# Kernel tuning notes

Hardware: AMD Instinct MI355X
Metric: run time of the kernel (lower is better)

The kernel has to match this reference:

```python
import math
import jax
import jax.numpy as jnp
from jax import lax

D_MODEL = 1024
BATCH = 16
SEQ = 2048
DEPTH = 2

GRID_W = 64
CTX_LEN = 256
EXPAND = 2
D_INNER = EXPAND * D_MODEL
A_HEADS = 8
A_HEAD_DIM = 64
A_V_DIM = 2 * A_HEAD_DIM
A_WIDTH = A_HEADS * A_V_DIM
POOL_WIDTH = D_INNER - A_WIDTH
POOL_WINDOWS = (2, 4, 8, 16)
POOL_GROUP = POOL_WIDTH // len(POOL_WINDOWS)
A_SPLITS = (A_WIDTH, 2 * A_WIDTH, 3 * A_WIDTH, 3 * A_WIDTH + POOL_WIDTH)
A_IN_COLS = 3 * A_WIDTH + POOL_WIDTH + D_INNER
Q_BLOCK = 128
ROPE_THETA = 10000.0
H_ORDER = 2
H_WIDTH = D_INNER
H_IN_COLS = (H_ORDER + 1) * H_WIDTH + D_INNER
SHORT_CONV = 3
FILTER_EMB = 33
FILTER_BANDS = (FILTER_EMB - 1) // 2
FILTER_HIDDEN = 64
DECAY_TARGET = 1e-2
FAST_DECAY_PCT = 0.3
SLOW_DECAY_PCT = 1.5
RMS_EPS = 1e-6
SUBLN_EPS = 1e-5
N_EVEN = (DEPTH + 1) // 2
N_ODD = DEPTH // 2


def rmsnorm(x, g, eps=RMS_EPS):
    xf = x.astype(jnp.float32)
    y = xf * lax.rsqrt(jnp.mean(xf * xf, axis=-1, keepdims=True) + eps)
    return (y * g.astype(jnp.float32)).astype(x.dtype)


def _ada(cond, w, b):
    return jnp.split(jax.nn.silu(cond) @ w + b, 3, axis=-1)


def _modulate(x, g, shift, scale):
    return rmsnorm(x, g) * (1 + scale) + shift


def _ctx_read_later(i):
    return any(j % 2 == 0 for j in range(i + 1, DEPTH))


def axial_rope_tables(rows, dtype):
    row = jnp.repeat(jnp.arange(rows), GRID_W).astype(jnp.float32)
    col = jnp.tile(jnp.arange(GRID_W), rows).astype(jnp.float32)
    half = A_HEAD_DIM // 2
    inv = ROPE_THETA ** (-jnp.arange(0, half, 2, dtype=jnp.float32) / half)
    ar, ac = row[:, None] * inv, col[:, None] * inv
    ang = jnp.concatenate([ar, ar, ac, ac], axis=-1)
    return jnp.cos(ang).astype(dtype), jnp.sin(ang).astype(dtype)


def apply_rope(t, cos, sin):
    r1, r2, c1, c2 = jnp.split(t, 4, axis=-1)
    rot = jnp.concatenate([-r2, r1, -c2, c1], axis=-1)
    return t * cos[:, None, :] + rot * sin[:, None, :]


def _split_heads_qk(t, cos=None, sin=None):
    b, n = t.shape[:2]
    t = t.reshape(b, n, 2 * A_HEADS, A_HEAD_DIM)
    if cos is not None:
        t = apply_rope(t, cos, sin)
    return t.reshape(b, n, A_HEADS, 2, A_HEAD_DIM)


def diff_attention(q, k, v, lam):
    s = jnp.einsum('bqhid,bkhid->bhiqk', q, k).astype(jnp.float32) * (A_HEAD_DIM ** -0.5)
    p = jax.nn.softmax(s, axis=-1)
    a = p[:, :, 0] - lam * p[:, :, 1]
    return jnp.einsum('bhqk,bkhe->bqhe', a.astype(v.dtype), v)


def blocked_diff_attention(q, k, v, lam):
    b, n = q.shape[:2]
    nb = n // Q_BLOCK
    qb = q.reshape(b, nb, Q_BLOCK, *q.shape[2:]).swapaxes(0, 1)
    ob = lax.map(lambda qi: diff_attention(qi, k, v, lam), qb)
    return ob.swapaxes(0, 1).reshape(b, n, *ob.shape[3:])


def multiscale_pool(p, pool_w, pool_scale):
    n = p.shape[1]
    pf = p.astype(jnp.float32)
    cs = jnp.concatenate([jnp.zeros_like(pf[:, :1]), jnp.cumsum(pf, axis=1)], axis=1)
    t = jnp.arange(n)
    outs = []
    for gi, win in enumerate(POOL_WINDOWS):
        lo = jnp.clip(t - win // 2, 0, n)
        hi = jnp.clip(t + win - win // 2, 0, n)
        sl = slice(gi * POOL_GROUP, (gi + 1) * POOL_GROUP)
        csg = cs[..., sl]
        mean = (csg[:, hi] - csg[:, lo]) / (hi - lo).astype(jnp.float32)[:, None]
        outs.append(mean - pf[..., sl])
    m = jnp.stack(outs, axis=2).astype(p.dtype)
    y = jnp.einsum('blgc,gcd->blgd', m, pool_w).reshape(p.shape)
    return y * pool_scale


def _diffpool_out(o, p, g, subln_g, pool_w, pool_scale, w_out, lam_init):
    o = rmsnorm(o, subln_g, SUBLN_EPS) * (1.0 - lam_init)
    o = o.reshape(*o.shape[:2], A_WIDTH)
    y = jnp.concatenate([o, multiscale_pool(p, pool_w, pool_scale)], axis=-1)
    return (y * jax.nn.silu(g)) @ w_out


def diffpool_layer(h_lat, h_ctx, cos, sin, w_in, lq1, lk1, lq2, lk2, subln_g, pool_w, pool_scale,
                   w_out, lam_init, update_ctx):
    f32 = jnp.float32
    lam = (jnp.exp(jnp.sum(lq1.astype(f32) * lk1.astype(f32)))
           - jnp.exp(jnp.sum(lq2.astype(f32) * lk2.astype(f32))) + lam_init)
    q, k, v, p, g = jnp.split(h_lat @ w_in, A_SPLITS, axis=-1)
    q = _split_heads_qk(q, cos, sin)
    k = _split_heads_qk(k, cos, sin)
    v = v.reshape(*v.shape[:2], A_HEADS, A_V_DIM)
    if update_ctx:
        q_c, k_c, v_c, p_c, g_c = jnp.split(h_ctx @ w_in, A_SPLITS, axis=-1)
    else:
        k_c, v_c = jnp.split(h_ctx @ w_in[:, A_WIDTH:3 * A_WIDTH], 2, axis=-1)
    k_c = _split_heads_qk(k_c)
    v_c = v_c.reshape(*v_c.shape[:2], A_HEADS, A_V_DIM)
    k_all = jnp.concatenate([k_c, k], axis=1)
    v_all = jnp.concatenate([v_c, v], axis=1)
    o = blocked_diff_attention(q, k_all, v_all, lam)
    y_lat = _diffpool_out(o, p, g, subln_g, pool_w, pool_scale, w_out, lam_init)
    y_ctx = None
    if update_ctx:
        o_c = diff_attention(_split_heads_qk(q_c), k_c, v_c, lam)
        y_ctx = _diffpool_out(o_c, p_c, g_c, subln_g, pool_w, pool_scale, w_out, lam_init)
    return y_lat, y_ctx


def short_conv(u, w, b):
    n = u.shape[1]
    pad = SHORT_CONV // 2
    up = jnp.pad(u, ((0, 0), (pad, SHORT_CONV - 1 - pad), (0, 0)))
    y = b
    for j in range(SHORT_CONV):
        y = y + up[:, j:j + n] * w[j]
    return y


def hyena_filters(n, w0, b0, f0, w1, b1, f1, w2, b2, f2, wout):
    f32 = jnp.float32
    t = jnp.linspace(0.0, 1.0, n, dtype=f32)[:, None]
    w = 2.0 * math.pi * jnp.arange(n, dtype=f32)[:, None] / n
    bands = jnp.linspace(1e-4, FILTER_BANDS - 1, FILTER_BANDS, dtype=f32)[None, :]
    z = jnp.concatenate([t, jnp.cos(bands * w), -jnp.sin(bands * w)], axis=-1)
    h = jnp.sin(f0.astype(f32) * (z @ w0.astype(f32) + b0.astype(f32)))
    h = jnp.sin(f1.astype(f32) * (h @ w1.astype(f32) + b1.astype(f32)))
    h = jnp.sin(f2.astype(f32) * (h @ w2.astype(f32) + b2.astype(f32)))
    h = (h @ wout.astype(f32)).reshape(n, H_ORDER, 2, H_WIDTH)
    max_decay = math.log(DECAY_TARGET) / FAST_DECAY_PCT
    min_decay = math.log(DECAY_TARGET) / SLOW_DECAY_PCT
    deltas = jnp.linspace(min_decay, max_decay, H_WIDTH, dtype=f32)
    decay = jnp.exp(-t * jnp.abs(deltas))
    h = h * decay[:, None, None, :]
    fwd, bwd = h[:, :, 0], h[:, :, 1]
    g = jnp.concatenate([fwd, jnp.zeros_like(fwd[:1]), bwd[1:][::-1]], axis=0)
    return jnp.fft.rfft(g, axis=0)


def long_conv(u, gf, bias):
    n = u.shape[1]
    uf32 = u.astype(jnp.float32)
    uf = jnp.fft.rfft(uf32, n=2 * n, axis=1)
    y = jnp.fft.irfft(uf * gf[None], n=2 * n, axis=1)[:, :n]
    return (y + uf32 * bias.astype(jnp.float32)).astype(u.dtype)


def hyena_mixer(h, w_in, conv_w, conv_b, w0, b0, f0, w1, b1, f1, w2, b2, f2, wout, fbias, w_out):
    proj = h @ w_in
    u = short_conv(proj[..., :(H_ORDER + 1) * H_WIDTH], conv_w, conv_b)
    gate = proj[..., (H_ORDER + 1) * H_WIDTH:]
    v, x1, x2 = jnp.split(u, H_ORDER + 1, axis=-1)
    gf = hyena_filters(h.shape[1], w0, b0, f0, w1, b1, f1, w2, b2, f2, wout)
    z = x1 * long_conv(v, gf[:, 0], fbias[0])
    z = x2 * long_conv(z, gf[:, 1], fbias[1])
    return (z * jax.nn.silu(gate)) @ w_out


def setup_inputs(seed: int = 0) -> dict:
    key = jax.random.key(seed)
    ks = iter(jax.random.split(key, 40))
    nrm = lambda shape, s: jax.random.normal(next(ks), shape, jnp.float32) * s
    D, E, FH = D_MODEL, D_INNER, FILTER_HIDDEN
    return {
        'x': nrm((BATCH, SEQ, D), 1.0),
        'c': nrm((BATCH, D), 1.0),
        'ctx': nrm((BATCH, CTX_LEN, D), 1.0),
        'c_ctx': nrm((D,), 1.0),
        'norm_g': 1.0 + nrm((DEPTH, D), 0.02),
        'ada_w': nrm((DEPTH, D, 3 * D), 0.2 * D ** -0.5),
        'ada_b': nrm((DEPTH, 3 * D), 0.02),
        'final_g': 1.0 + nrm((D,), 0.02),
        'a_w_in': nrm((N_EVEN, D, A_IN_COLS), D ** -0.5),
        'a_lam_q1': nrm((N_EVEN, A_HEAD_DIM), 0.1),
        'a_lam_k1': nrm((N_EVEN, A_HEAD_DIM), 0.1),
        'a_lam_q2': nrm((N_EVEN, A_HEAD_DIM), 0.1),
        'a_lam_k2': nrm((N_EVEN, A_HEAD_DIM), 0.1),
        'a_subln_g': 1.0 + nrm((N_EVEN, A_V_DIM), 0.02),
        'a_pool_w': nrm((N_EVEN, len(POOL_WINDOWS), POOL_GROUP, POOL_GROUP), POOL_GROUP ** -0.5),
        'a_pool_scale': 0.5 + nrm((N_EVEN, POOL_WIDTH), 0.05),
        'a_w_out': nrm((N_EVEN, E, D), E ** -0.5),
        'h_w_in': nrm((N_ODD, D, H_IN_COLS), D ** -0.5),
        'h_conv_w': nrm((N_ODD, SHORT_CONV, (H_ORDER + 1) * H_WIDTH), SHORT_CONV ** -0.5),
        'h_conv_b': nrm((N_ODD, (H_ORDER + 1) * H_WIDTH), 0.02),
        'h_filt_w0': nrm((N_ODD, FILTER_EMB, FH), FILTER_EMB ** -0.5),
        'h_filt_b0': nrm((N_ODD, FH), 0.1),
        'h_filt_f0': 1.0 + nrm((N_ODD, FH), 0.1),
        'h_filt_w1': nrm((N_ODD, FH, FH), FH ** -0.5),
        'h_filt_b1': nrm((N_ODD, FH), 0.1),
        'h_filt_f1': 1.0 + nrm((N_ODD, FH), 0.1),
        'h_filt_w2': nrm((N_ODD, FH, FH), FH ** -0.5),
        'h_filt_b2': nrm((N_ODD, FH), 0.1),
        'h_filt_f2': 1.0 + nrm((N_ODD, FH), 0.1),
        'h_filt_wout': nrm((N_ODD, FH, 2 * H_ORDER * H_WIDTH), 0.02),
        'h_filt_bias': nrm((N_ODD, H_ORDER, H_WIDTH), 0.5),
        'h_w_out': nrm((N_ODD, E, D), E ** -0.5),
    }


def reference(x, c, ctx, c_ctx, norm_g, ada_w, ada_b, final_g, a_w_in, a_lam_q1, a_lam_k1, a_lam_q2,
              a_lam_k2, a_subln_g, a_pool_w, a_pool_scale, a_w_out, h_w_in, h_conv_w, h_conv_b,
# ... rest of the reference not shown
```

## Files before the change

kernel.hip:

```cpp
#include <hip/hip_runtime.h>
#include <hip/hip_cooperative_groups.h>
#include <cstdio>
#include <cstdint>
namespace cg = cooperative_groups;

#define DI __device__ __forceinline__
#define LAS __attribute__((address_space(3)))
typedef unsigned short u16;
typedef short bf16x8 __attribute__((ext_vector_type(8)));
typedef float f32x4 __attribute__((ext_vector_type(4)));
typedef float f32x2 __attribute__((ext_vector_type(2)));
typedef float f32x16 __attribute__((ext_vector_type(16)));
typedef unsigned u32x4 __attribute__((ext_vector_type(4)));
typedef unsigned u32x2 __attribute__((ext_vector_type(2)));
typedef __bf16 bf16x2_t __attribute__((ext_vector_type(2)));

DI unsigned pk2(float lo, float hi) { bf16x2_t v = __builtin_convertvector((f32x2){lo, hi}, bf16x2_t); return __builtin_bit_cast(unsigned, v); }
DI float bflo(unsigned w) { return __uint_as_float(w << 16); }
DI float bfhi(unsigned w) { return __uint_as_float(w & 0xffff0000u); }
DI float bf1(u16 h) { return __uint_as_float(((unsigned)h) << 16); }
DI float silu_f(float v) { return v * __builtin_amdgcn_rcpf(1.f + __builtin_amdgcn_exp2f(-1.4426950408889634f * v)); }
template <int M> DI float swz_xor(float v) { return __int_as_float(__builtin_amdgcn_ds_swizzle(__float_as_int(v), 0x1f | (M << 10))); }
DI float wave_sum(float v) {
  v += swz_xor<1>(v); v += swz_xor<2>(v); v += swz_xor<4>(v); v += swz_xor<8>(v); v += swz_xor<16>(v);
// ... 188 lines not shown
            u16* dst = isq ? Q + ((size_t)(b * 16 + sh) * SEQ + t) * 64 + d : K + ((size_t)(b * 16 + sh) * KALL + CTXL + t) * 64 + d;
            *(u32x4*)dst = pack8(o0, o1);
          }
        }
      if (!isq) {
        const int b = (u.pm * 256) >> 11;
#pragma unroll
        for (int bj = 0; bj < 2; ++bj) { const int sh = ((pn & 3) * 256 + bj * 128 + wc * 32) >> 6;
          atomicMax(kpart + (b * 16 + sh) * 8 + (wc & 1) * 4 + fq, __float_as_uint(nmax[bj] * 1.02f)); }
      }
    } else if (pn < 12) {
#pragma unroll
      for (int ai = 0; ai < 2; ++ai)
#pragma unroll
        for (int m = 0; m < 4; ++m) {
          const int row = row0 + ai * 128 + m * 16;
#pragma unroll
          for (int bj = 0; bj < 2; ++bj) {
            const int col = (pn - 8) * 256 + bj * 128 + wc * 32 + 8 * fq;
            *(u32x4*)(P + (size_t)row * 1024 + col) = pack8(acc[ai][bj][m][0], acc[ai][bj][m][1]);
          }
        }
    } else {
#pragma unroll
      for (int ai = 0; ai < 2; ++ai)
#pragma unroll
        for (int m = 0; m < 4; ++m) {
          const int row = row0 + ai * 128 + m * 16;
#pragma unroll
          for (int bj = 0; bj < 2; ++bj) {
            const int col = (pn - 12) * 256 + bj * 128 + wc * 32 + 8 * fq;
            f32x4 v0 = acc[ai][bj][m][0], v1 = acc[ai][bj][m][1];
#pragma unroll
            for (int e = 0; e < 4; ++e) { v0[e] = silu_f(v0[e]); v1[e] = silu_f(v1[e]); }
            *(u32x4*)(G + (size_t)row * 2048 + col) = pack8(v0, v1);
          }
        }
    }
  }
};
struct EpiVt {
  static constexpr bool PERM = true;
  u16* Vt; int shift, toff;
  DI void operator()(const AccT& acc, const Unit& u, int wr, int wc, int fr, int fq) const {
    const int f0 = u.pm * 256 + wr * 64 + fr;
#pragma unroll
    for (int ai = 0; ai < 2; ++ai)
#pragma unroll
      for (int m = 0; m < 4; ++m) {
        const int f = f0 + ai * 128 + m * 16;
#pragma unroll
        for (int bj = 0; bj < 2; ++bj) {
          const int tok = u.pn * 256 + bj * 128 + wc * 32 + 8 * fq, b = tok >> shift, t = tok & ((1 << shift) - 1);
          u16* dst = Vt + ((size_t)(b * 8 + (f >> 7)) * 128 + (f & 127)) * KALL + toff + (t & ~15) + 4 * ((t >> 3) & 1);
          const f32x4 a0 = acc[ai][bj][m][0], a1 = acc[ai][bj][m][1];
          u32x2 w0, w1; w0.x = pk2(a0[0], a0[1]); w0.y = pk2(a0[2], a0[3]); w1.x = pk2(a1[0], a1[1]); w1.y = pk2(a1[2], a1[3]);
          *(u32x2*)dst = w0; *(u32x2*)(dst + 8) = w1;
        }
      }
  }
};
struct EpiCtxK {
  static constexpr bool PERM = true;
  u16* K; unsigned* kpart;
  DI void operator()(const AccT& acc, const Unit& u, int wr, int wc, int fr, int fq) const {
    const int row0 = u.pm * 256 + wr * 64 + fr;
    float nmax[2] = {0.f, 0.f};
#pragma unroll
    for (int ai = 0; ai < 2; ++ai)
#pragma unroll
      for (int m = 0; m < 4; ++m) {
        const int row = row0 + ai * 128 + m * 16, b = row >> 8, t = row & 255;
#pragma unroll
        for (int bj = 0; bj < 2; ++bj) {
          const int col = u.pn * 256 + bj * 128 + wc * 32 + 8 * fq, sh = col >> 6, d = col & 63;
          const f32x4 o0 = acc[ai][bj][m][0], o1 = acc[ai][bj][m][1];
          nmax[bj] = fmaxf(nmax[bj], (o0[0] * o0[0] + o0[1] * o0[1]) + (o0[2] * o0[2] + o0[3] * o0[3]) + (o1[0] * o1[0] + o1[1] * o1[1]) + (o1[2] * o1[2] + o1[3] * o1[3]));
          *(u32x4*)(K + ((size_t)(b * 16 + sh) * KALL + t) * 64 + d) = pack8(o0, o1);
        }
      }
    const int b = u.pm;
#pragma unroll
    for (int bj = 0; bj < 2; ++bj) { const int sh = (u.pn * 256 + bj * 128 + wc * 32) >> 6;
      atomicMax(kpart + (b * 16 + sh) * 8 + (wc & 1) * 4 + fq, __float_as_uint(nmax[bj] * 1.02f)); }
  }
};
struct EpiPool {
  static constexpr bool PERM = true;
  u16* G; const float* pscale; int grp;
  DI void operator()(const AccT& acc, const Unit& u, int wr, int wc, int fr, int fq) const {
    const int row0 = u.pm * 256 + wr * 64 + fr;
#pragma unroll
    for (int bj = 0; bj < 2; ++bj) {
      const int col = grp * 256 + bj * 128 + wc * 32 + 8 * fq;
      const f32x4 ps0 = *(const f32x4*)(pscale + col), ps1 = *(const f32x4*)(pscale + col + 4);
#pragma unroll
      for (int ai = 0; ai < 2; ++ai)
#pragma unroll
        for (int m = 0; m < 4; ++m) {
          const int row = row0 + ai * 128 + m * 16;
          u16* p = G + (size_t)row * 2048 + 1024 + col;
          const u32x4 gv = *(const u32x4*)p;
          f32x4 g0 = {bflo(gv.x), bfhi(gv.x), bflo(gv.y), bfhi(gv.y)}, g1 = {bflo(gv.z), bfhi(gv.z), bflo(gv.w), bfhi(gv.w)};
          *(u32x4*)p = pack8(acc[ai][bj][m][0] * ps0 * g0, acc[ai][bj][m][1] * ps1 * g1);
        }
    }
  }
};
struct EpiResid {
  static constexpr bool PERM = false;
// ... 58 lines not shown
  {
    LAS float* sc = (LAS float*)lds;
    for (int item = bid; item < 96; item += G) {
      const int l = item / 48, r2 = item % 48, ks = r2 / 6, cb = r2 % 6;
      __syncthreads();
      for (int i = tid; i < 17 * 128; i += 512) { const int rr = i >> 7, k = ks * 128 + (i & 127); const float cv = rr < 16 ? p.in[I_C][rr * 1024 + k] : p.in[I_CCTX][k]; sc[i] = silu_f(cv); }
      __syncthreads();
      const int j = cb * 512 + tid;
      float a[17];
#pragma unroll
      for (int rr = 0; rr < 17; ++rr) a[rr] = 0.f;
      const float* W = p.in[I_ADAW] + (size_t)l * 1024 * 3072 + (size_t)(ks * 128) * 3072 + j;
#pragma unroll 16
      for (int kk = 0; kk < 128; ++kk) { const float w = W[(size_t)kk * 3072];
#pragma unroll
        for (int rr = 0; rr < 17; ++rr) a[rr] += sc[rr * 128 + kk] * w; }
      float* o = (float*)(ws + WS_ADAP) + (size_t)((l * 8 + ks) * 17) * 3072 + j;
#pragma unroll
      for (int rr = 0; rr < 17; ++rr) o[(size_t)rr * 3072] = a[rr];
    }
    __syncthreads();
  }
  if (bid == G - 1) {
    float* rope = (float*)(ws + WS_ROPE);
    for (int i = tid; i < 1024; i += 512) { const int pos = i >> 4, jj = i & 15; const float inv = powf(10000.f, -(float)jj / 16.f), ang = (float)pos * inv; rope[i] = cosf(ang); rope[1024 + i] = sinf(ang); }
  }
  {
    LAS float* mw = (LAS float*)(lds + 71680);
    __syncthreads();
#pragma unroll
    for (int q = 0; q < 5; ++q) { const int i = tid + 512 * q; if (i < 2112) mw[i] = p.in[I_FW0][i]; }
#pragma unroll
    for (int q = 0; q < 8; ++q) { const int i = tid + 512 * q; mw[2112 + i] = p.in[I_FW1][i]; mw[6208 + i] = p.in[I_FW2][i]; }
    __syncthreads();
    for (int t = bid * 8 + wave; t < SEQ; t += G * 8) {
      const float tl = (float)t / 2047.f, w = 6.283185307179586f * (float)t / 2048.f;
      float zv = 0.f;
      if (lane == 0) zv = tl;
      else if (lane < 33) { const int i = (lane - 1) & 15; const float band = 1e-4f + (float)i * ((15.f - 1e-4f) / 15.f); zv = lane < 17 ? cosf(band * w) : -sinf(band * w); }
      float a = 0.f;
#pragma unroll
      for (int i = 0; i < 33; ++i) a += __uint_as_float(__builtin_amdgcn_readlane(__float_as_uint(zv), i)) * mw[i * 64 + lane];
      float h = sinf(p.in[I_FF0][lane] * (a + p.in[I_FB0][lane]));
      a = 0.f;
#pragma unroll
      for (int i = 0; i < 64; ++i) a += __uint_as_float(__builtin_amdgcn_readlane(__float_as_uint(h), i)) * mw[2112 + i * 64 + lane];
      h = sinf(p.in[I_FF1][lane] * (a + p.in[I_FB1][lane]));
      a = 0.f;
#pragma unroll
      for (int i = 0; i < 64; ++i) a += __uint_as_float(__builtin_amdgcn_readlane(__float_as_uint(h), i)) * mw[6208 + i * 64 + lane];
      h = sinf(p.in[I_FF2][lane] * (a + p.in[I_FB2][lane]));
      ((float*)(ws + WS_H3))[t * 64 + lane] = h;
    }
  }
  {
    LAS float* scr = (LAS float*)lds + wave * (64 * 33);
    constexpr int I_A = 16 * 192, I_AO = 32 * 32, I_P = 128, I_H = 16 * 256, I_HO = 32 * 32, NIT = I_A + I_AO + I_P + I_H + I_HO;
    for (int it = bid * 8 + wave; it < NIT; it += G * 8) {
      int r = it;
      if (r < I_A) { const int kb = r / 192, nb = r % 192, n0 = nb * 32; const int drow = n0 < 2048 ? n0 : (n0 < 3072 ? n0 + 3072 : n0 - 1024);
        tr_item(p.in[I_AWIN], 1024, 6144, (u16*)(ws + WS_WA), kb * 64, n0, drow, scr, lane); continue; } r -= I_A;
      if (r < I_AO) { const int kb = r / 32, nb = r % 32; tr_item(p.in[I_AWOUT], 2048, 1024, (u16*)(ws + WS_WAO), kb * 64, nb * 32, nb * 32, scr, lane); continue; } r -= I_AO;
      if (r < I_P) { const int g = r / 32, q = r % 32, kb = q / 8, nb = q % 8; tr_item(p.in[I_POOLW] + g * 65536, 256, 256, (u16*)(ws + WS_PW) + g * 65536, kb * 64, nb * 32, nb * 32, scr, lane); continue; } r -= I_P;
      if (r < I_H) { const int kb = r / 256, nb = r % 256, n0 = nb * 32; const int part = n0 >> 11, c = n0 & 2047; const int drow = (c >> 9) * 2048 + part * 512 + (c & 511);
        tr_item(p.in[I_HWIN], 1024, 8192, (u16*)(ws + WS_WH), kb * 64, n0, drow, scr, lane); continue; } r -= I_H;
      { const int kb = r / 32, nb = r % 32; tr_item(p.in[I_HWOUT], 2048, 1024, (u16*)(ws + WS_WHO), kb * 64, nb * 32, nb * 32, scr, lane); }
    }
  }
}

DI void mod_vectors(const Params& p, int wv, int l, int r, LAS float* gs, LAS float* sh, float* gate_out) {
  const float* adaP = (const float*)(p.ws + WS_ADAP);
  for (int j = OTID(wv); j < 1024; j += 512) {
    float s0 = p.in[I_ADAB][l * 3072 + j], s1 = p.in[I_ADAB][l * 3072 + 1024 + j], s2 = p.in[I_ADAB][l * 3072 + 2048 + j];
#pragma unroll
    for (int ks = 0; ks < 8; ++ks) { const float* a = adaP + (size_t)((l * 8 + ks) * 17 + r) * 3072 + j; s0 += a[0]; s1 += a[1024]; s2 += a[2048]; }
    sh[j] = s0; gs[j] = p.in[I_NORMG][l * 1024 + j] * (1.f + s1);
    if (gate_out) gate_out[j] = s2;
  }
}
DI void mod_row(const float* xrow, u16* orow, const LAS float* gs, const LAS float* sh, int lane) {
  f32x4 v[4]; float ss = 0.f;
#pragma unroll
  for (int j = 0; j < 4; ++j) { v[j] = *(const f32x4*)(xrow + 4 * lane + 256 * j); ss += (v[j][0] * v[j][0] + v[j][1] * v[j][1]) + (v[j][2] * v[j][2] + v[j][3] * v[j][3]); }
  const float rstd = rsqrtf(wave_sum(ss) * (1.f / 1024.f) + 1e-6f);
#pragma unroll
  for (int j = 0; j < 4; ++j) {
    const int c = 4 * lane + 256 * j;
    const f32x4 g4 = *(const LAS f32x4*)(gs + c), s4 = *(const LAS f32x4*)(sh + c);
    const f32x4 o = v[j] * rstd * g4 + s4;
    u32x2 w; w.x = pk2(o[0], o[1]); w.y = pk2(o[2], o[3]);
    *(u32x2*)(orow + c) = w;
  }
}

DI void phase1(const Params& p, LAS unsigned char* lds, int wv) {
  const int lane = lane_id(), wave = wv, tid = wv * 64 + lane, bid = blockIdx.x, G = gridDim.x;
  unsigned char* ws = p.ws;
  {
    const float* H3 = (const float*)(ws + WS_H3);
    const float* wout = p.in[I_FWOUT];
    u16* F = (u16*)(ws + WS_F);
    const float mind = -3.0701134573253945f, maxd = -15.350567286626973f;
    LAS float* Hs = (LAS float*)lds;
    LAS float* Wl = (LAS float*)(lds + 16384) + wave * 2048;
    for (int it = bid; it < 1024; it += G) {
      const int tb = it & 31, cs = it >> 5, t = tb * 64 + lane, colb = cs * 256 + wave * 32, dir = (colb >> 11) & 1, o = colb >> 12;
      __syncthreads();
#pragma unroll
      for (int q = 0; q < 2; ++q) { const int idx = tid + 512 * q, tt = idx >> 4, j4 = idx & 15;
        const f32x4 h4 = *(const f32x4*)(H3 + (size_t)(tb * 64 + tt) * 64 + j4 * 4);
        Hs[(4 * j4) * 64 + tt] = h4[0]; Hs[(4 * j4 + 1) * 64 + tt] = h4[1]; Hs[(4 * j4 + 2) * 64 + tt] = h4[2]; Hs[(4 * j4 + 3) * 64 + tt] = h4[3]; }
#pragma unroll
      for (int q = 0; q < 8; ++q) { const int j = q * 8 + (lane >> 3), c4 = lane & 7;
        *(LAS f32x4*)(Wl + j * 32 + c4 * 4) = *(const f32x4*)(wout + (size_t)j * 8192 + colb + c4 * 4); }
      __syncthreads();
      f32x4 acc[8];
#pragma unroll
      for (int c = 0; c < 8; ++c) acc[c] = (f32x4){0.f, 0.f, 0.f, 0.f};
#pragma unroll 4
      for (int j = 0; j < 64; ++j) {
        const float h = Hs[j * 64 + lane];
#pragma unroll
        for (int c = 0; c < 8; ++c) acc[c] += h * *(const LAS f32x4*)(Wl + j * 32 + c * 4);
      }
      const float tl = (float)t / 2047.f;
#pragma unroll
      for (int c = 0; c < 8; ++c)
#pragma unroll
        for (int e = 0; e < 4; ++e) {
          const int cch = (colb + c * 4 + e) & 2047;
          const float delta = fabsf(mind + (float)cch * ((maxd - mind) / 2047.f));
          const float val = acc[c][e] * expf(-tl * delta);
          u16* Fr = F + (size_t)(cch * 2 + o) * 4096;
          const int idx = dir == 0 ? 2047 - t : (t > 0 ? 2047 + t : 4095);
          Fr[idx] = (dir == 1 && t == 0) ? (u16)0 : (u16)(pk2(val, 0.f) & 0xffffu);
        }
    }
  }
  {
    LAS float* gs = (LAS float*)lds; LAS float* sh = gs + 1024; LAS float* gsc = sh + 1024; LAS float* shc = gsc + 1024;
    const int b = bid >> 4;
    float* gate = (float*)(ws + WS_GATE);
    __syncthreads();
    mod_vectors(p, wv, 0, b, gs, sh, (bid & 15) == 0 ? gate + b * 1024 : nullptr);
    mod_vectors(p, wv, 0, 16, gsc, shc, nullptr);
    __syncthreads();
    for (int i = 0; i < 16; ++i) { const int row = bid * 128 + wave * 16 + i; mod_row(p.in[I_X] + (size_t)row * 1024, (u16*)(ws + WS_H) + (size_t)row * 1024, gs, sh, lane); }
    for (int i = 0; i < 2; ++i) { const int row = bid * 16 + wave * 2 + i; mod_row(p.in[I_CTX] + (size_t)row * 1024, (u16*)(ws + WS_HC) + (size_t)row * 1024, gsc, shc, lane); }
    __syncthreads();
  }
}

DI void pool_means(const Params& p, int wv) {
  const u16* P = (const u16*)((unsigned char*)p.out + 64 * MB);
  u16* M4 = (u16*)(p.ws + WS_H);
  for (int gid = blockIdx.x * 512 + OTID(wv); gid < NB * 64 * 128; gid += gridDim.x * 512) {
    const int ch = gid & 127, r = (gid >> 7) & 63, b = gid >> 13, gi = ch >> 5, hw = 1 << gi;
    const u16* base = P + (size_t)b * SEQ * 1024 + ch * 8;
    const int t0 = r * 32;
    float s[8];
#pragma unroll
    for (int e = 0; e < 8; ++e) s[e] = 0.f;
    for (int q = t0 - hw; q < t0 + hw; ++q) if (q >= 0 && q < SEQ) { const u32x4 v = *(const u32x4*)(base + (size_t)q * 1024);
      s[0] += bflo(v.x); s[1] += bfhi(v.x); s[2] += bflo(v.y); s[3] += bfhi(v.y); s[4] += bflo(v.z); s[5] += bfhi(v.z); s[6] += bflo(v.w); s[7] += bfhi(v.w); }
#pragma unroll 4
    for (int t = t0; t < t0 + 32; ++t) {
      const int lo = max(t - hw, 0), hi = min(t + hw, SEQ);
      const float inv = 1.f / (float)(hi - lo);
      const u32x4 c = *(const u32x4*)(base + (size_t)t * 1024);
      u32x4 o;
      o.x = pk2(s[0] * inv - bflo(c.x), s[1] * inv - bfhi(c.x)); o.y = pk2(s[2] * inv - bflo(c.y), s[3] * inv - bfhi(c.y));
      o.z = pk2(s[4] * inv - bflo(c.z), s[5] * inv - bfhi(c.z)); o.w = pk2(s[6] * inv - bflo(c.w), s[7] * inv - bfhi(c.w));
      *(u32x4*)(M4 + ((size_t)b * SEQ + t) * 1024 + ch * 8) = o;
      if (t + hw < SEQ) { const u32x4 v = *(const u32x4*)(base + (size_t)(t + hw) * 1024);
        s[0] += bflo(v.x); s[1] += bfhi(v.x); s[2] += bflo(v.y); s[3] += bfhi(v.y); s[4] += bflo(v.z); s[5] += bfhi(v.z); s[6] += bflo(v.w); s[7] += bfhi(v.w); }
      if (t - hw >= 0) { const u32x4 v = *(const u32x4*)(base + (size_t)(t - hw) * 1024);
        s[0] -= bflo(v.x); s[1] -= bfhi(v.x); s[2] -= bflo(v.y); s[3] -= bfhi(v.y); s[4] -= bflo(v.z); s[5] -= bfhi(v.z); s[6] -= bflo(v.w); s[7] -= bfhi(v.w); }
    }
  }
}

constexpr int AT_KSTR = 144, AT_VSTR = 144, AT_K1 = 9216, AT_V = 18432, AT_STAGE = 36864;
#define MFMA32(a, b, c) __builtin_amdgcn_mfma_f32_32x32x16_bf16((a), (b), (c), 0, 0, 0)
template <bool ZS> DI void att_tile(const LAS unsigned char* st, int sub, int ql, int hh, const bf16x8 (&qf)[4], float nshift, f32x16 (&O)[4], float& l) {
  const LAS unsigned char* kb_ = st + sub * AT_K1 + ql * AT_KSTR + 16 * hh;
  const LAS unsigned char* vb_ = st + AT_V + ql * AT_VSTR + 16 * hh;
  f32x16 S[2];
#pragma unroll
  for (int kb = 0; kb < 2; ++kb) {
#pragma unroll
    for (int r = 0; r < 16; ++r) S[kb][r] = ZS ? 0.f : nshift;
#pragma unroll
    for (int ks = 0; ks < 4; ++ks) { const bf16x8 kf = *(const LAS bf16x8*)(kb_ + kb * (32 * AT_KSTR) + ks * 32); S[kb] = MFMA32(kf, qf[ks], S[kb]); }
  }
  float ps = 0.f;
#pragma unroll
  for (int kb = 0; kb < 2; ++kb)
#pragma unroll
    for (int r = 0; r < 16; ++r) { const float e = __builtin_amdgcn_exp2f(S[kb][r]); S[kb][r] = e; ps += e; }
  l += ps;
#pragma unroll
  for (int kb = 0; kb < 2; ++kb)
#pragma unroll
    for (int s2 = 0; s2 < 2; ++s2) {
      u32x4 pw; pw.x = pk2(S[kb][8 * s2], S[kb][8 * s2 + 1]); pw.y = pk2(S[kb][8 * s2 + 2], S[kb][8 * s2 + 3]); pw.z = pk2(S[kb][8 * s2 + 4], S[kb][8 * s2 + 5]); pw.w = pk2(S[kb][8 * s2 + 6], S[kb][8 * s2 + 7]);
      const bf16x8 pf = __builtin_bit_cast(bf16x8, pw);
#pragma unroll
      for (int blk = 0; blk < 4; ++blk) {
        const LAS unsigned char* va = vb_ + blk * (32 * AT_VSTR) + (32 * kb + 16 * s2) * 2;
        O[blk] = MFMA32(*(const LAS bf16x8*)va, pf, O[blk]);
      }
    }
}
DI void attention_phase(const Params& p, LAS unsigned char* lds, int wv, bool dry = false) {
  const int lane = lane_id(), tid = wv * 64 + lane;
  const int sub = wv >> 2, qg = wv & 3, ql = lane & 31, hh = lane >> 5, px = (lane ^ 32) * 4;
  const u16* Qb = (const u16*)p.out; const u16* Kb = (const u16*)(p.ws + WS_K); const u16* Vtb = (const u16*)(p.ws + WS_VT); u16* G = (u16*)(p.ws + WS_G);
  float lam;
  { const float a = p.in[I_LQ1][lane] * p.in[I_LK1][lane], b2 = p.in[I_LQ2][lane] * p.in[I_LK2][lane]; lam = expf(wave_sum(a)) - expf(wave_sum(b2)) + 0.2f; }
  const int krow = tid >> 3, kc = tid & 7;
  const unsigned koff = (unsigned)(krow * 128 + kc * 16), voff = (unsigned)(krow * (KALL * 2) + kc * 16);
  for (int it = 0; it < 8; ++it) {
    const int xj = blockIdx.x >> 3, bh = it * 16 + (blockIdx.x & 7) * 2 + (xj >> 4), qblk = xj & 15, b = bh >> 3, h = bh & 7;
    const char* kbase = (const char*)(Kb + (size_t)(b * 16 + 2 * h) * KALL * 64);
    const char* vbase = (const char*)(Vtb + (size_t)(b * 8 + h) * 128 * KALL);
    const int qrow = qblk * 128 + qg * 32 + ql;
    const u16* qp = Qb + ((size_t)(b * 16 + 2 * h + sub) * SEQ + qrow) * 64 + 8 * hh;
    bf16x8 qf[4];
#pragma unroll
    for (int ks = 0; ks < 4; ++ks) qf[ks] = *(const bf16x8*)(qp + 16 * ks);
    float nshift;
    { const float* kp = (const float*)(p.ws + WS_KPART) + (b * 16 + 2 * h + sub) * 8;
      float k2 = 0.f;
#pragma unroll
      for (int e = 0; e < 8; ++e) k2 += kp[e];
      float q2 = 0.f;
#pragma unroll
      for (int ks = 0; ks < 4; ++ks)
#pragma unroll
        for (int e = 0; e < 8; ++e) { const float qv = bf1((u16)qf[ks][e]); q2 += qv * qv; }
      q2 += bperm(px, q2);
      nshift = -sqrtf(q2 * k2); }
    const bool zs = __builtin_amdgcn_ballot_w64(nshift < -100.f) == 0ull;
    u32x4 ra[4];
#define AT_LOAD(kt_) do { const char* kb_ = kbase + (size_t)(kt_) * 8192; const char* vb_ = vbase + (size_t)(kt_) * 128; \
      ra[0] = *(const u32x4*)(kb_ + koff); ra[1] = *(const u32x4*)(kb_ + (size_t)KALL * 128 + koff); ra[2] = *(const u32x4*)(vb_ + voff); ra[3] = *(const u32x4*)(vb_ + (size_t)64 * KALL * 2 + voff); } while (0)
#define AT_WRITE(sn_) do { LAS unsigned char* s_ = (sn_); \
      *(LAS u32x4*)(s_ + krow * AT_KSTR + kc * 16) = ra[0]; *(LAS u32x4*)(s_ + AT_K1 + krow * AT_KSTR + kc * 16) = ra[1]; \
      *(LAS u32x4*)(s_ + AT_V + krow * AT_VSTR + kc * 16) = ra[2]; *(LAS u32x4*)(s_ + AT_V + (64 + krow) * AT_VSTR + kc * 16) = ra[3]; } while (0)
    AT_LOAD(0);
    __syncthreads();
    AT_WRITE(lds);
    __syncthreads();
    f32x16 O[4];
#pragma unroll
    for (int blk = 0; blk < 4; ++blk)
#pragma unroll
      for (int r = 0; r < 16; ++r) O[blk][r] = 0.f;
    float l = 0.f;
    if (zs) {
      for (int kt = 0; kt < KALL / 64; ++kt) {
        const bool more = kt + 1 < KALL / 64;
        if (more) AT_LOAD(kt + 1);
        att_tile<true>(lds + (kt & 1) * AT_STAGE, sub, ql, hh, qf, 0.f, O, l);
        if (more) AT_WRITE(lds + ((kt + 1) & 1) * AT_STAGE);
        __syncthreads();
      }
    } else {
      for (int kt = 0; kt < KALL / 64; ++kt) {
        const bool more = kt + 1 < KALL / 64;
        if (more) AT_LOAD(kt + 1);
        att_tile<false>(lds + (kt & 1) * AT_STAGE, sub, ql, hh, qf, nshift, O, l);
        if (more) AT_WRITE(lds + ((kt + 1) & 1) * AT_STAGE);
        __syncthreads();
      }
    }
#undef AT_LOAD
#undef AT_WRITE
    l += bperm(px, l);
    const float invl = 1.f / l;
    LAS float* X = (LAS float*)lds + qg * 4096;
    if (sub == 1) {
#pragma unroll
      for (int blk = 0; blk < 4; ++blk)
#pragma unroll
        for (int r = 0; r < 16; ++r) { const int dv = 32 * blk + (r & 3) + 8 * (r >> 2) + 4 * hh; X[dv * 32 + ql] = O[blk][r] * invl; }
    }
    __syncthreads();
    if (sub == 0) {
      float ss = 0.f;
#pragma unroll
      for (int blk = 0; blk < 4; ++blk)
#pragma unroll
        for (int r = 0; r < 16; ++r) { const int dv = 32 * blk + (r & 3) + 8 * (r >> 2) + 4 * hh; const float o = O[blk][r] * invl - lam * X[dv * 32 + ql]; O[blk][r] = o; ss += o * o; }
      ss += bperm(px, ss);
      const float rinv = rsqrtf(ss * (1.f / 128.f) + 1e-5f) * 0.8f;
      u16* grow = G + (size_t)(b * SEQ + qrow) * 2048 + h * 128;
#pragma unroll
      for (int blk = 0; blk < 4; ++blk)
#pragma unroll
        for (int g4 = 0; g4 < 4; ++g4) {
          const int dv = 32 * blk + 8 * g4 + 4 * hh;
// ... 99 lines not shown
    for (int a = 0; a < 16; ++a) acc[a] = (f32x4){0.f, 0.f, 0.f, 0.f};
    toeplitz_mma(acc, FLw, lds, wv, lane);
    {
      const int l2 = lane_id(), b = l2 & 15, kq = l2 >> 4;
      const float bias = fb[c];
#pragma unroll
      for (int a = 0; a < 16; ++a) {
        const int t = 256 * wv + 16 * a + 4 * kq;
        const u32x2 uu = *(const LAS u32x2*)(lds + b * CV_USTR + t * 2), xx = *(const LAS u32x2*)(lds + CV_X + b * CV_USTR + t * 2);
        const f32x4 u4 = {bflo(uu.x), bfhi(uu.x), bflo(uu.y), bfhi(uu.y)}, x4 = {bflo(xx.x), bfhi(xx.x), bflo(xx.y), bfhi(xx.y)};
        acc[a] = x4 * (acc[a] + bias * u4);
      }
    }
    __syncthreads();
    { const int l2 = lane_id(), b = l2 & 15, kq = l2 >> 4;
#pragma unroll
      for (int a = 0; a < 16; ++a) {
        const int t = 256 * wv + 16 * a + 4 * kq;
        u32x2 o; o.x = pk2(acc[a][0], acc[a][1]); o.y = pk2(acc[a][2], acc[a][3]);
        *(LAS u32x2*)(lds + b * CV_USTR + t * 2) = o;
        acc[a] = (f32x4){0.f, 0.f, 0.f, 0.f};
      } }
    { const int t2 = wv * 64 + lane_id();
      conv_load_filter(F + (size_t)(c * 2 + 1) * 4096, FLw, t2);
      conv_load_row(Ut + (size_t)(1024 + cc) * NTOK, Ut + (size_t)(1536 + cc) * NTOK, lds + CV_X, cw[4096 + c], cw[6144 + 4096 + c], cw[2 * 6144 + 4096 + c], cbp[4096 + c], t2); }
    __syncthreads();
    toeplitz_mma(acc, FLw, lds, wv, lane);
    {
      const int l2 = lane_id(), b = l2 & 15, kq = l2 >> 4;
      const float bias = fb[2048 + c];
#pragma unroll
      for (int a = 0; a < 16; ++a) {
        const int t = 256 * wv + 16 * a + 4 * kq;
        const u32x2 uu = *(const LAS u32x2*)(lds + b * CV_USTR + t * 2), xx = *(const LAS u32x2*)(lds + CV_X + b * CV_USTR + t * 2);
        const f32x4 z4 = {bflo(uu.x), bfhi(uu.x), bflo(uu.y), bfhi(uu.y)}, x4 = {bflo(xx.x), bfhi(xx.x), bflo(xx.y), bfhi(xx.y)};
        const f32x4 r = x4 * (acc[a] + bias * z4);
        u32x2 o; o.x = pk2(r[0], r[1]); o.y = pk2(r[2], r[3]);
        *(LAS u32x2*)(lds + CV_X + b * CV_USTR + t * 2) = o;
      }
    }
    __syncthreads();
    { const int t2 = wv * 64 + lane_id();
      u16* zrow = Zt + (size_t)c * NTOK;
#pragma unroll
      for (int kj = 0; kj < 8; ++kj) { const int k = t2 + 512 * kj, b = k >> 8, t0 = (k & 255) * 8;
        *(u32x4*)(zrow + (size_t)k * 8) = *(const LAS u32x4*)(lds + CV_X + b * CV_USTR + t0 * 2); } }
  }
  __syncthreads();
}

DI void transpose_phase(const Params& p, LAS unsigned char* lds, int wv) {
  const int lane = lane_id(), wave = wv;
  const u16* Zt = (const u16*)(p.ws + WS_ZT); u16* Z = (u16*)(p.ws + WS_Z);
  LAS unsigned char* scr = lds + wave * 9344;
  for (int it = blockIdx.x * 8 + wave; it < 32 * 512; it += gridDim.x * 8) {
    const int cb = it & 31, tb = it >> 5, c0 = cb * 64, tok0 = tb * 64;
#pragma unroll
    for (int i = 0; i < 8; ++i) { const int cr = (lane >> 3) + 8 * i, tc = lane & 7;
      *(LAS u32x4*)(scr + cr * 144 + (cr >> 3) * 16 + tc * 16) = *(const u32x4*)(Zt + (size_t)(c0 + cr) * NTOK + tok0 + tc * 8); }
    __builtin_amdgcn_wave_barrier();
#pragma unroll
    for (int i = 0; i < 8; ++i) { const int tk = (lane >> 3) + 8 * i, cc = lane & 7;
      const LAS u16* s = (const LAS u16*)(scr + (cc * 8) * 144 + cc * 16 + tk * 2);
      u32x4 o;
      o.x = (unsigned)s[0] | ((unsigned)s[72] << 16); o.y = (unsigned)s[144] | ((unsigned)s[216] << 16);
      o.z = (unsigned)s[288] | ((unsigned)s[360] << 16); o.w = (unsigned)s[432] | ((unsigned)s[504] << 16);
      *(u32x4*)(Z + (size_t)(tok0 + tk) * 2048 + c0 + cc * 8) = o; }
    __builtin_amdgcn_wave_barrier();
  }
}

#define GS() do { ep += gridDim.x; gsync(bar, ep, wv); } while (0)
__global__ void __launch_bounds__(512, 2) fwd_megakernel(Params p) {
  extern __shared__ __attribute__((aligned(16))) unsigned char shm[];
  LAS unsigned char* lds = (LAS unsigned char*)shm;
  const int wv = __builtin_amdgcn_readfirstlane((int)threadIdx.x >> 6);
  cg::this_grid().sync();
  unsigned char* ws = p.ws;
  unsigned* bar = (unsigned*)ws; unsigned ep = 0;
  const int bid = blockIdx.x;
  u16* Qb = (u16*)p.out; u16* Pb = (u16*)((unsigned char*)p.out + 64 * MB);
  float* gate = (float*)(ws + WS_GATE);

  phase0(p, lds, wv);
  GS();
  phase1(p, lds, wv);
  GS();
  { EpiL0Main E; E.Q = Qb; E.K = (u16*)(ws + WS_K); E.P = Pb; E.G = (u16*)(ws + WS_G); E.rope = (const float*)(ws + WS_ROPE); E.kpart = (unsigned*)(ws + WS_KPART);
    run_gemm(wv, lds, (const u16*)(ws + WS_H), 1024, (const u16*)(ws + WS_WA), 1024, NTOK, 5120, 1024, 0, E);
#ifdef REP_G0
    run_gemm(wv, lds, (const u16*)(ws + WS_H), 1024, (const u16*)(ws + WS_WA), 1024, NTOK, 5120, 1024, 0, E);
#endif
  }
  { EpiVt E; E.Vt = (u16*)(ws + WS_VT); E.shift = 11; E.toff = CTXL;
    run_gemm(wv, lds, (const u16*)(ws + WS_WA) + (size_t)5120 * 1024, 1024, (const u16*)(ws + WS_H), 1024, 1024, NTOK, 1024, 0, E); }
  { EpiCtxK E; E.K = (u16*)(ws + WS_K); E.kpart = (unsigned*)(ws + WS_KPART);
    run_gemm(wv, lds, (const u16*)(ws + WS_HC), 1024, (const u16*)(ws + WS_WA) + (size_t)1024 * 1024, 1024, NCTX, 1024, 1024, 0, E); }
  { EpiVt E; E.Vt = (u16*)(ws + WS_VT); E.shift = 8; E.toff = 0;
    run_gemm(wv, lds, (const u16*)(ws + WS_WA) + (size_t)5120 * 1024, 1024, (const u16*)(ws + WS_HC), 1024, 1024, NCTX, 1024, 192, E); }
  GS();
  pool_means(p, wv);
#ifdef REP_ATT
  attention_phase(p, lds, wv, true);
#endif
  attention_phase(p, lds, wv);
  GS();
#pragma unroll
  for (int g = 0; g < 4; ++g) { EpiPool E; E.G = (u16*)(ws + WS_G); E.pscale = p.in[I_POOLS]; E.grp = g;
    run_gemm(wv, lds, (const u16*)(ws + WS_H) + g * 256, 1024, (const u16*)(ws + WS_PW) + g * 65536, 256, NTOK, 256, 256, (g & 1) * 128, E); }
  GS();
  { EpiResid E; E.src = p.in[I_X]; E.dst = p.out; E.gate = gate;
    run_gemm(wv, lds, (const u16*)(ws + WS_G), 2048, (const u16*)(ws + WS_WAO), 2048, NTOK, 1024, 2048, 0, E); }
  GS();
  {
    const int lane = lane_id(), wave = wv;
    LAS float* gs = (LAS float*)lds; LAS float* sh = gs + 1024;
    const int b = bid >> 4;
    mod_vectors(p, wv, 1, b, gs, sh, (bid & 15) == 0 ? gate + 16384 + b * 1024 : nullptr);
    __syncthreads();
    for (int i = 0; i < 16; ++i) { const int row = bid * 128 + wave * 16 + i; mod_row(p.out + (size_t)row * 1024, (u16*)(ws + WS_H) + (size_t)row * 1024, gs, sh, lane); }
    __syncthreads();
  }
  GS();
  for (int grp = 0; grp < 4; ++grp) {
    { EpiPlain E; E.O = (u16*)(ws + WS_UT); E.ldc = NTOK;
      run_gemm(wv, lds, (const u16*)(ws + WS_WH) + (size_t)grp * 2048 * 1024, 1024, (const u16*)(ws + WS_H), 1024, 2048, NTOK, 1024, 0, E);
#ifdef REP_G1
      run_gemm(wv, lds, (const u16*)(ws + WS_WH) + (size_t)grp * 2048 * 1024, 1024, (const u16*)(ws + WS_H), 1024, 2048, NTOK, 1024, 0, E);
#endif
    }
    GS();
    conv_phase(p, lds, grp, wv);
#ifdef REP_CONV
    conv_phase(p, lds, grp, wv);
#endif
    GS();
  }
  transpose_phase(p, lds, wv);
  GS();
  { EpiResid E; E.src = p.out; E.dst = p.out; E.gate = gate + 16384;
    run_gemm(wv, lds, (const u16*)(ws + WS_Z), 2048, (const u16*)(ws + WS_WHO), 2048, NTOK, 1024, 2048, 0, E); }
  GS();
  const int lane = lane_id(), wave = wv;
  for (int i = 0; i < 16; ++i) {
    const int row = bid * 128 + wave * 16 + i; float* xr = p.out + (size_t)row * 1024;
    f32x4 v[4]; float ss = 0.f;
#pragma unroll
    for (int j = 0; j < 4; ++j) { v[j] = *(const f32x4*)(xr + 4 * lane + 256 * j); ss += (v[j][0] * v[j][0] + v[j][1] * v[j][1]) + (v[j][2] * v[j][2] + v[j][3] * v[j][3]); }
    const float rstd = rsqrtf(wave_sum(ss) * (1.f / 1024.f) + 1e-6f);
#pragma unroll
    for (int j = 0; j < 4; ++j) { const f32x4 g4 = *(const f32x4*)(p.in[I_FINALG] + 4 * lane + 256 * j); *(f32x4*)(xr + 4 * lane + 256 * j) = v[j] * rstd * g4; }
  }
}

constexpr int LDS_BYTES = 148480;

extern "C" void kernel_launch(void* const* d_in, const int* in_sizes, int n_in, void* d_out, int out_size, void* d_ws, size_t ws_size, hipStream_t stream) {
  static int grid_blocks = 0;
  if (grid_blocks == 0) {
    if (n_in != 32 || out_size != NTOK * DM || ws_size < WS_END) { fprintf(stderr, "kernel_launch: unexpected shapes (n_in %d out %d ws %zu)\n", n_in, out_size, ws_size); grid_blocks = -1; return; }
    int dev = 0, cus = 0, per_cu = 0;
    hipGetDevice(&dev);
    hipDeviceGetAttribute(&cus, hipDeviceAttributeMultiprocessorCount, dev);
// ... 15 lines not shown
```

Baseline: 3.350 ms.

## Fold pooling projection into input weights and fuse pool scale/gate into means

Precomputes the composition of the pooling projection with the input projection's pool columns during setup, so the per-token pooling GEMM and its grid sync are removed from the layer. The pool_means pass now applies the pool scale and SiLU-gate multiply directly and writes into the gate buffer. It also changes the V-transpose layout and attention V LDS stride to unpadded/split stores, and removes the swizzle offset in the transpose scratch. This trades a large per-token GEMM for a small weight-space GEMM, at the cost of possible LDS bank conflicts and different rounding from premultiplied bf16 weights.

```diff
diff --git a/kernel.hip b/kernel.hip
--- a/kernel.hip
+++ b/kernel.hip
@@ -264,10 +264,7 @@
 #pragma unroll
         for (int bj = 0; bj < 2; ++bj) {
           const int tok = u.pn * 256 + bj * 128 + wc * 32 + 8 * fq, b = tok >> shift, t = tok & ((1 << shift) - 1);
-          u16* dst = Vt + ((size_t)(b * 8 + (f >> 7)) * 128 + (f & 127)) * KALL + toff + (t & ~15) + 4 * ((t >> 3) & 1);
-          const f32x4 a0 = acc[ai][bj][m][0], a1 = acc[ai][bj][m][1];
-          u32x2 w0, w1; w0.x = pk2(a0[0], a0[1]); w0.y = pk2(a0[2], a0[3]); w1.x = pk2(a1[0], a1[1]); w1.y = pk2(a1[2], a1[3]);
-          *(u32x2*)dst = w0; *(u32x2*)(dst + 8) = w1;
+          *(u32x4*)(Vt + ((size_t)(b * 8 + (f >> 7)) * 128 + (f & 127)) * KALL + toff + t) = pack8(acc[ai][bj][m][0], acc[ai][bj][m][1]);
         }
       }
   }
@@ -432,6 +429,13 @@
       h = sinf(p.in[I_FF2][lane] * (a + p.in[I_FB2][lane]));
       ((float*)(ws + WS_H3))[t * 64 + lane] = h;
     }
+  }
+  {
+    u16* WPB = (u16*)(ws + WS_G);
+    for (int i = bid * 512 + tid; i < 1024 * 256; i += G * 512) { const int k = i >> 8, c4 = i & 255;
+      const f32x4 v = *(const f32x4*)(p.in[I_AWIN] + (size_t)k * 6144 + 3072 + c4 * 4);
+      u32x2 w; w.x = pk2(v[0], v[1]); w.y = pk2(v[2], v[3]);
+      *(u32x2*)(WPB + (size_t)k * 1024 + c4 * 4) = w; }
   }
   {
     LAS float* scr = (LAS float*)lds + wave * (64 * 33);
@@ -518,6 +522,10 @@
         }
     }
   }
+  __syncthreads();
+#pragma unroll 1
+  for (int g = 0; g < 4; ++g) { EpiPlain E; E.O = (u16*)(ws + WS_WA) + (size_t)(2048 + g * 256) * 1024; E.ldc = 1024;
+    run_gemm(wv, lds, (const u16*)(ws + WS_PW) + g * 65536, 256, (const u16*)(ws + WS_G) + g * 256, 1024, 256, 1024, 256, 256 - 4 * g, E); }
   {
     LAS float* gs = (LAS float*)lds; LAS float* sh = gs + 1024; LAS float* gsc = sh + 1024; LAS float* shc = gsc + 1024;
     const int b = bid >> 4;
@@ -534,11 +542,12 @@
 
 DI void pool_means(const Params& p, int wv) {
   const u16* P = (const u16*)((unsigned char*)p.out + 64 * MB);
-  u16* M4 = (u16*)(p.ws + WS_H);
+  u16* G = (u16*)(p.ws + WS_G); const float* pscale = p.in[I_POOLS];
   for (int gid = blockIdx.x * 512 + OTID(wv); gid < NB * 64 * 128; gid += gridDim.x * 512) {
     const int ch = gid & 127, r = (gid >> 7) & 63, b = gid >> 13, gi = ch >> 5, hw = 1 << gi;
     const u16* base = P + (size_t)b * SEQ * 1024 + ch * 8;
     const int t0 = r * 32;
+    const f32x4 ps0 = *(const f32x4*)(pscale + ch * 8), ps1 = *(const f32x4*)(pscale + ch * 8 + 4);
     float s[8];
 #pragma unroll
     for (int e = 0; e < 8; ++e) s[e] = 0.f;
@@ -549,10 +558,12 @@
       const int lo = max(t - hw, 0), hi = min(t + hw, SEQ);
       const float inv = 1.f / (float)(hi - lo);
       const u32x4 c = *(const u32x4*)(base + (size_t)t * 1024);
+      u16* gp = G + ((size_t)b * SEQ + t) * 2048 + 1024 + ch * 8;
+      const u32x4 gv = *(const u32x4*)gp;
       u32x4 o;
-      o.x = pk2(s[0] * inv - bflo(c.x), s[1] * inv - bfhi(c.x)); o.y = pk2(s[2] * inv - bflo(c.y), s[3] * inv - bfhi(c.y));
-      o.z = pk2(s[4] * inv - bflo(c.z), s[5] * inv - bfhi(c.z)); o.w = pk2(s[6] * inv - bflo(c.w), s[7] * inv - bfhi(c.w));
-      *(u32x4*)(M4 + ((size_t)b * SEQ + t) * 1024 + ch * 8) = o;
+      o.x = pk2((s[0] * inv - bflo(c.x)) * ps0[0] * bflo(gv.x), (s[1] * inv - bfhi(c.x)) * ps0[1] * bfhi(gv.x)); o.y = pk2((s[2] * inv - bflo(c.y)) * ps0[2] * bflo(gv.y), (s[3] * inv - bfhi(c.y)) * ps0[3] * bfhi(gv.y));
+      o.z = pk2((s[4] * inv - bflo(c.z)) * ps1[0] * bflo(gv.z), (s[5] * inv - bfhi(c.z)) * ps1[1] * bfhi(gv.z)); o.w = pk2((s[6] * inv - bflo(c.w)) * ps1[2] * bflo(gv.w), (s[7] * inv - bfhi(c.w)) * ps1[3] * bfhi(gv.w));
+      *(u32x4*)gp = o;
       if (t + hw < SEQ) { const u32x4 v = *(const u32x4*)(base + (size_t)(t + hw) * 1024);
         s[0] += bflo(v.x); s[1] += bfhi(v.x); s[2] += bflo(v.y); s[3] += bfhi(v.y); s[4] += bflo(v.z); s[5] += bfhi(v.z); s[6] += bflo(v.w); s[7] += bfhi(v.w); }
       if (t - hw >= 0) { const u32x4 v = *(const u32x4*)(base + (size_t)(t - hw) * 1024);
@@ -561,11 +572,11 @@
   }
 }
 
-constexpr int AT_KSTR = 144, AT_VSTR = 144, AT_K1 = 9216, AT_V = 18432, AT_STAGE = 36864;
+constexpr int AT_KSTR = 144, AT_VSTR = 136, AT_K1 = 9216, AT_V = 18432, AT_STAGE = 35840;
 #define MFMA32(a, b, c) __builtin_amdgcn_mfma_f32_32x32x16_bf16((a), (b), (c), 0, 0, 0)
 template <bool ZS> DI void att_tile(const LAS unsigned char* st, int sub, int ql, int hh, const bf16x8 (&qf)[4], float nshift, f32x16 (&O)[4], float& l) {
   const LAS unsigned char* kb_ = st + sub * AT_K1 + ql * AT_KSTR + 16 * hh;
-  const LAS unsigned char* vb_ = st + AT_V + ql * AT_VSTR + 16 * hh;
+  const LAS unsigned char* vb_ = st + AT_V + ql * AT_VSTR + 8 * hh;
   f32x16 S[2];
 #pragma unroll
   for (int kb = 0; kb < 2; ++kb) {
@@ -589,7 +600,9 @@
 #pragma unroll
       for (int blk = 0; blk < 4; ++blk) {
         const LAS unsigned char* va = vb_ + blk * (32 * AT_VSTR) + (32 * kb + 16 * s2) * 2;
-        O[blk] = MFMA32(*(const LAS bf16x8*)va, pf, O[blk]);
+        const u32x2 lo = *(const LAS u32x2*)va, hi = *(const LAS u32x2*)(va + 16);
+        const u32x4 vw = {lo.x, lo.y, hi.x, hi.y};
+        O[blk] = MFMA32(__builtin_bit_cast(bf16x8, vw), pf, O[blk]);
       }
     }
 }
@@ -628,7 +641,8 @@
       ra[0] = *(const u32x4*)(kb_ + koff); ra[1] = *(const u32x4*)(kb_ + (size_t)KALL * 128 + koff); ra[2] = *(const u32x4*)(vb_ + voff); ra[3] = *(const u32x4*)(vb_ + (size_t)64 * KALL * 2 + voff); } while (0)
 #define AT_WRITE(sn_) do { LAS unsigned char* s_ = (sn_); \
       *(LAS u32x4*)(s_ + krow * AT_KSTR + kc * 16) = ra[0]; *(LAS u32x4*)(s_ + AT_K1 + krow * AT_KSTR + kc * 16) = ra[1]; \
-      *(LAS u32x4*)(s_ + AT_V + krow * AT_VSTR + kc * 16) = ra[2]; *(LAS u32x4*)(s_ + AT_V + (64 + krow) * AT_VSTR + kc * 16) = ra[3]; } while (0)
+      *(LAS u32x2*)(s_ + AT_V + krow * AT_VSTR + kc * 16) = (u32x2){ra[2].x, ra[2].y}; *(LAS u32x2*)(s_ + AT_V + krow * AT_VSTR + kc * 16 + 8) = (u32x2){ra[2].z, ra[2].w}; \
+      *(LAS u32x2*)(s_ + AT_V + (64 + krow) * AT_VSTR + kc * 16) = (u32x2){ra[3].x, ra[3].y}; *(LAS u32x2*)(s_ + AT_V + (64 + krow) * AT_VSTR + kc * 16 + 8) = (u32x2){ra[3].z, ra[3].w}; } while (0)
     AT_LOAD(0);
     __syncthreads();
     AT_WRITE(lds);
@@ -834,16 +848,16 @@
 DI void transpose_phase(const Params& p, LAS unsigned char* lds, int wv) {
   const int lane = lane_id(), wave = wv;
   const u16* Zt = (const u16*)(p.ws + WS_ZT); u16* Z = (u16*)(p.ws + WS_Z);
-  LAS unsigned char* scr = lds + wave * 9344;
+  LAS unsigned char* scr = lds + wave * (64 * 144);
   for (int it = blockIdx.x * 8 + wave; it < 32 * 512; it += gridDim.x * 8) {
     const int cb = it & 31, tb = it >> 5, c0 = cb * 64, tok0 = tb * 64;
 #pragma unroll
     for (int i = 0; i < 8; ++i) { const int cr = (lane >> 3) + 8 * i, tc = lane & 7;
-      *(LAS u32x4*)(scr + cr * 144 + (cr >> 3) * 16 + tc * 16) = *(const u32x4*)(Zt + (size_t)(c0 + cr) * NTOK + tok0 + tc * 8); }
+      *(LAS u32x4*)(scr + cr * 144 + tc * 16) = *(const u32x4*)(Zt + (size_t)(c0 + cr) * NTOK + tok0 + tc * 8); }
     __builtin_amdgcn_wave_barrier();
 #pragma unroll
     for (int i = 0; i < 8; ++i) { const int tk = (lane >> 3) + 8 * i, cc = lane & 7;
-      const LAS u16* s = (const LAS u16*)(scr + (cc * 8) * 144 + cc * 16 + tk * 2);
+      const LAS u16* s = (const LAS u16*)(scr + (cc * 8) * 144 + tk * 2);
       u32x4 o;
       o.x = (unsigned)s[0] | ((unsigned)s[72] << 16); o.y = (unsigned)s[144] | ((unsigned)s[216] << 16);
       o.z = (unsigned)s[288] | ((unsigned)s[360] << 16); o.w = (unsigned)s[432] | ((unsigned)s[504] << 16);
@@ -887,10 +901,6 @@
 #endif
   attention_phase(p, lds, wv);
   GS();
-#pragma unroll
-  for (int g = 0; g < 4; ++g) { EpiPool E; E.G = (u16*)(ws + WS_G); E.pscale = p.in[I_POOLS]; E.grp = g;
-    run_gemm(wv, lds, (const u16*)(ws + WS_H) + g * 256, 1024, (const u16*)(ws + WS_PW) + g * 65536, 256, NTOK, 256, 256, (g & 1) * 128, E); }
-  GS();
   { EpiResid E; E.src = p.in[I_X]; E.dst = p.out; E.gate = gate;
     run_gemm(wv, lds, (const u16*)(ws + WS_G), 2048, (const u16*)(ws + WS_WAO), 2048, NTOK, 1024, 2048, 0, E); }
   GS();
```

Result: faster. 3.271 ms (-2.4%).
